# Performance work log

Hardware: AMD Instinct MI355X
Metric: run time of the kernel (lower is better)

## Reference

```python
"""Two-layer chunk-causal hybrid encoder trunk.

Layer 0 (even): one combined input projection feeds two parallel head groups,
  A = forgetting attention (FoX, data-dependent cumulative-sum logit bias, per-frame causal)
  B = chunked attention over own chunk + 8 previous chunks with a learned clipped relative-position bias;
  head outputs are concatenated into one output projection.
Layer 1 (odd): one combined input projection feeds
  C = stick-breaking attention (strictly causal, log-space stick-breaking weights)
  D = multi-head latent attention (low-rank q / kv compression, decoupled rotary key);
  concatenated into one output projection.
Every layer: pre-RMSNorm residual mixer, then pre-RMSNorm residual squared-ReLU MLP. Final RMSNorm.

Inputs: x (BATCH, SEQ, D_MODEL) float32, positions (BATCH, SEQ) int32 (stream frame index).
Output: (BATCH, SEQ, D_MODEL).
"""
import jax, jax.numpy as jnp
from jax import lax
import numpy as np

D_MODEL = 1024
BATCH = 4
SEQ = 4096
DEPTH = 2

CHUNK = 64
QBLOCK = 128
HEAD_DIM = 64
EPS = 1e-6
H_FOX = 8
H_CHK = 8
N_LEFT_CHUNKS = 8
BAND = (N_LEFT_CHUNKS + 1) * CHUNK
REL_CLIP = 256
N_REL = CHUNK - 1 + REL_CLIP + 1
FORGET_BIAS = 3.0
H_SB = 8
H_MLA = 8
Q_LORA = 384
KV_LORA = 256
NOPE_DIM = 64
ROPE_DIM = 32
V_DIM = 64
ROPE_THETA = 10000.0
D_FF = 4 * D_MODEL
N_EVEN = (DEPTH + 1) // 2
N_ODD = DEPTH // 2

W_FOX = H_FOX * HEAD_DIM
W_CHK = H_CHK * HEAD_DIM
W_SB = H_SB * HEAD_DIM
W_MLA = H_MLA * V_DIM
SPLIT_AB = [W_FOX, W_FOX, W_FOX, H_FOX, W_CHK, W_CHK, W_CHK]
SPLIT_CD = [W_SB, W_SB, W_SB, Q_LORA, KV_LORA, ROPE_DIM]
IN_AB = sum(SPLIT_AB)
IN_CD = sum(SPLIT_CD)
MIX_AB = W_FOX + W_CHK
MIX_CD = W_SB + W_MLA


def _split(h, sizes):
    return jnp.split(h, np.cumsum(sizes)[:-1].tolist(), axis=-1)


def rmsnorm(x, g):
    xf = x.astype(jnp.float32)
    y = xf * lax.rsqrt(jnp.mean(xf * xf, axis=-1, keepdims=True) + EPS)
    return (y * g.astype(jnp.float32)).astype(x.dtype)


def rope(x, positions):
    half = ROPE_DIM // 2
    inv_freq = ROPE_THETA ** (-jnp.arange(half, dtype=jnp.float32) / half)
    ang = positions.astype(jnp.float32)[..., None] * inv_freq
    cos = jnp.cos(ang)[:, :, None, :]
    sin = jnp.sin(ang)[:, :, None, :]
    x1 = x[..., :half].astype(jnp.float32)
    x2 = x[..., half:].astype(jnp.float32)
    out = jnp.concatenate([x1 * cos - x2 * sin, x2 * cos + x1 * sin], axis=-1)
    return out.astype(x.dtype)


def _sweep_query_blocks(block_fn, seq):
    out = lax.map(block_fn, jnp.arange(seq // QBLOCK))
    nb, b, qb, h, dv = out.shape
    return jnp.moveaxis(out, 0, 1).reshape(b, nb * qb, h, dv)


def fox_attention(q, k, v, log_f):
    seq = q.shape[1]
    scale = HEAD_DIM ** -0.5
    cum = jnp.transpose(jnp.cumsum(log_f, axis=1), (0, 2, 1))
    k_pos = jnp.arange(seq)

    def block(i):
        start = i * QBLOCK
        qb = lax.dynamic_slice_in_dim(q, start, QBLOCK, axis=1)
        cq = lax.dynamic_slice_in_dim(cum, start, QBLOCK, axis=2)
        q_pos = start + jnp.arange(QBLOCK)
        s = jnp.einsum('bqhd,bkhd->bhqk', qb, k).astype(jnp.float32) * scale
        s = s + cq[..., :, None] - cum[..., None, :]
        mask = k_pos[None, :] <= q_pos[:, None]
        p = jax.nn.softmax(jnp.where(mask, s, -jnp.inf), axis=-1)
        return jnp.einsum('bhqk,bkhd->bqhd', p.astype(v.dtype), v)

    return _sweep_query_blocks(block, seq)


def chunked_relpos_attention(q, k, v, rel_bias):
    b, seq, h, d = q.shape
    nc = seq // CHUNK
    left = N_LEFT_CHUNKS * CHUNK
    scale = HEAD_DIM ** -0.5

    def band(t):
        tp = jnp.pad(t, ((0, 0), (left, 0), (0, 0), (0, 0)))
        tp = tp.reshape(b, nc + N_LEFT_CHUNKS, CHUNK, h, d)
        return jnp.concatenate([tp[:, i:i + nc] for i in range(N_LEFT_CHUNKS + 1)], axis=2)

    kb, vb = band(k), band(v)
    qc = q.reshape(b, nc, CHUNK, h, d)
    rel = np.arange(CHUNK)[:, None] + left - np.arange(BAND)[None, :]
    rel_idx = np.clip(rel, -(CHUNK - 1), REL_CLIP) + (CHUNK - 1)
    bias = rel_bias[:, rel_idx].astype(jnp.float32)
    s = jnp.einsum('bcqhd,bckhd->bhcqk', qc, kb).astype(jnp.float32) * scale
    s = s + bias[None, :, None]
    key_abs = jnp.arange(nc)[:, None] * CHUNK - left + jnp.arange(BAND)[None, :]
    valid = (key_abs >= 0)[None, None, :, None, :]
    p = jax.nn.softmax(jnp.where(valid, s, -jnp.inf), axis=-1)
    out = jnp.einsum('bhcqk,bckhd->bcqhd', p.astype(v.dtype), vb)
    return out.reshape(b, seq, h, d)


def stick_breaking_attention(q, k, v):
    seq = q.shape[1]
    scale = HEAD_DIM ** -0.5
    k_pos = jnp.arange(seq)

    def block(i):
        start = i * QBLOCK
        qb = lax.dynamic_slice_in_dim(q, start, QBLOCK, axis=1)
        q_pos = start + jnp.arange(QBLOCK)
        z = jnp.einsum('bqhd,bkhd->bhqk', qb, k).astype(jnp.float32) * scale
        mask = k_pos[None, :] < q_pos[:, None]
        log_beta = jax.nn.log_sigmoid(z)
        log_keep = jnp.where(mask, jax.nn.log_sigmoid(-z), 0.0)
        suffix = lax.cumsum(log_keep, axis=3, reverse=True) - log_keep
        a = jnp.where(mask, jnp.exp(log_beta + suffix), 0.0)
        return jnp.einsum('bhqk,bkhd->bqhd', a.astype(v.dtype), v)

    return _sweep_query_blocks(block, seq)


def mla_attention(q_nope, q_rope, k_nope, k_rope, v):
    seq = q_nope.shape[1]
    scale = (NOPE_DIM + ROPE_DIM) ** -0.5
    k_chunk = jnp.arange(seq) // CHUNK

    def block(i):
        start = i * QBLOCK
        qn = lax.dynamic_slice_in_dim(q_nope, start, QBLOCK, axis=1)
        qr = lax.dynamic_slice_in_dim(q_rope, start, QBLOCK, axis=1)
        q_chunk = (start + jnp.arange(QBLOCK)) // CHUNK
        s = (jnp.einsum('bqhd,bkhd->bhqk', qn, k_nope)
             + jnp.einsum('bqhr,bkr->bhqk', qr, k_rope)).astype(jnp.float32) * scale
        mask = k_chunk[None, :] <= q_chunk[:, None]
        p = jax.nn.softmax(jnp.where(mask, s, -jnp.inf), axis=-1)
        return jnp.einsum('bhqk,bkhd->bqhd', p.astype(v.dtype), v)

    return _sweep_query_blocks(block, seq)


def even_mixer(h, w_in, b_forget, rel_bias, w_out):
    b, s, _ = h.shape
    qa, ka, va, fa, qb, kb, vb = _split(h @ w_in, SPLIT_AB)
    heads = lambda t, n: t.reshape(b, s, n, HEAD_DIM)
    log_f = jax.nn.log_sigmoid((fa + b_forget).astype(jnp.float32))
    o_a = fox_attention(heads(qa, H_FOX), heads(ka, H_FOX), heads(va, H_FOX), log_f)
    o_b = chunked_relpos_attention(heads(qb, H_CHK), heads(kb, H_CHK), heads(vb, H_CHK), rel_bias)
    o = jnp.concatenate([o_a.reshape(b, s, W_FOX), o_b.reshape(b, s, W_CHK)], axis=-1)
    return o @ w_out


def odd_mixer(h, positions, w_in, q_norm, kv_norm, w_uq, w_ukv, w_out):
    b, s, _ = h.shape
    qc, kc, vc, c_q, c_kv, k_r = _split(h @ w_in, SPLIT_CD)
    heads = lambda t, n, d: t.reshape(b, s, n, d)
    o_c = stick_breaking_attention(heads(qc, H_SB, HEAD_DIM), heads(kc, H_SB, HEAD_DIM), heads(vc, H_SB, HEAD_DIM))
    q_full = heads(rmsnorm(c_q, q_norm) @ w_uq, H_MLA, NOPE_DIM + ROPE_DIM)
    q_nope, q_rope = q_full[..., :NOPE_DIM], rope(q_full[..., NOPE_DIM:], positions)
    kv_full = heads(rmsnorm(c_kv, kv_norm) @ w_ukv, H_MLA, NOPE_DIM + V_DIM)
    k_nope, v_d = kv_full[..., :NOPE_DIM], kv_full[..., NOPE_DIM:]
    k_rope = rope(k_r[:, :, None, :], positions)[:, :, 0, :]
    o_d = mla_attention(q_nope, q_rope, k_nope, k_rope, v_d)
    o = jnp.concatenate([o_c.reshape(b, s, W_SB), o_d.reshape(b, s, W_MLA)], axis=-1)
    return o @ w_out


def squared_relu_mlp(h, w_up, w_down):
    return jnp.square(jax.nn.relu(h @ w_up)) @ w_down


def setup_inputs(seed: int = 0) -> dict:
    key = jax.random.key(seed)
    ks = jax.random.split(key, 20)
    nrm = lambda k, shape, fan_in: jax.random.normal(k, shape, jnp.float32) * fan_in ** -0.5
    gain = lambda k, shape: 1.0 + 0.05 * jax.random.normal(k, shape, jnp.float32)
    x = jax.random.normal(ks[0], (BATCH, SEQ, D_MODEL), jnp.float32)
    offset = jax.random.randint(ks[1], (BATCH, 1), 0, 100000, dtype=jnp.int32)
    positions = offset + jnp.arange(SEQ, dtype=jnp.int32)[None, :]
    return {
        "x": x,
        "positions": positions,
        "norm_mix": gain(ks[2], (DEPTH, D_MODEL)),
        "norm_mlp": gain(ks[3], (DEPTH, D_MODEL)),
        "norm_final": gain(ks[4], (D_MODEL,)),
        "w_in_ab": nrm(ks[5], (N_EVEN, D_MODEL, IN_AB), D_MODEL),
        "b_forget": FORGET_BIAS + 0.5 * jax.random.normal(ks[6], (N_EVEN, H_FOX), jnp.float32),
        "rel_bias": 0.2 * jax.random.normal(ks[7], (N_EVEN, H_CHK, N_REL), jnp.float32),
        "w_out_ab": nrm(ks[8], (N_EVEN, MIX_AB, D_MODEL), MIX_AB),
        "w_in_cd": nrm(ks[9], (N_ODD, D_MODEL, IN_CD), D_MODEL),
        "q_norm": gain(ks[10], (N_ODD, Q_LORA)),
        "kv_norm": gain(ks[11], (N_ODD, KV_LORA)),
        "w_uq": nrm(ks[12], (N_ODD, Q_LORA, H_MLA * (NOPE_DIM + ROPE_DIM)), Q_LORA),
        "w_ukv": nrm(ks[13], (N_ODD, KV_LORA, H_MLA * (NOPE_DIM + V_DIM)), KV_LORA),
        "w_out_cd": nrm(ks[14], (N_ODD, MIX_CD, D_MODEL), MIX_CD),
        "w_up": nrm(ks[15], (DEPTH, D_MODEL, D_FF), D_MODEL),
        "w_down": nrm(ks[16], (DEPTH, D_FF, D_MODEL), D_FF),
    }


def reference(x, positions, norm_mix, norm_mlp, norm_final, w_in_ab, b_forget, rel_bias, w_out_ab,
              w_in_cd, q_norm, kv_norm, w_uq, w_ukv, w_out_cd, w_up, w_down):
    for layer in range(DEPTH):
        h = rmsnorm(x, norm_mix[layer])
        if layer % 2 == 0:
            e = layer // 2
            x = x + even_mixer(h, w_in_ab[e], b_forget[e], rel_bias[e], w_out_ab[e])
        else:
            o = layer // 2
            x = x + odd_mixer(h, positions, w_in_cd[o], q_norm[o], kv_norm[o], w_uq[o], w_ukv[o], w_out_cd[o])
        x = x + squared_relu_mlp(rmsnorm(x, norm_mlp[layer]), w_up[layer], w_down[layer])
    return rmsnorm(x, norm_final)
```

## Files before the change

### kernel.hip

```cpp
#include <hip/hip_runtime.h>
#include <hip/hip_cooperative_groups.h>
#include <cstdio>
#include <cstdint>
#include <cmath>
namespace cg = cooperative_groups;
namespace pg8 {
#define PG8_LAS __attribute__((address_space(3)))
typedef unsigned short bf16_t;
typedef short bf16x8 __attribute__((ext_vector_type(8)));
typedef float f32x4 __attribute__((ext_vector_type(4)));
typedef unsigned u32x4 __attribute__((ext_vector_type(4)));
constexpr int BM = 256, BK = 64, HALF = 128, HTB = HALF * BK * 2  , STAGE_BYTES = 8 * HTB, NXCD = 8, WGM = 8;

__host__ __device__ __forceinline__ int lds_byte(int r, int c) { const int st = (r >> 4) * 2 + (c >> 5), rr = r & 15, cc = c & 31, ob = rr * 64 + cc * 2; return st * 1024 + (ob ^ (((ob >> 9) & 1) << 5)); }
__host__ __device__ __forceinline__ void stage_rc(int b, int& R, int& C) { const int st = b / 1024, sb = b % 1024, swz = sb ^ (((sb >> 9) & 1) << 5); R = (st >> 1) * 16 + swz / 64; C = (st & 1) * 32 + (swz % 64) / 2; }
__host__ __device__ __forceinline__ int perm32(int rho) { const int n = rho >> 4, i = rho & 15; return 8 * (i >> 2) + 4 * n + (i & 3); }

struct Unit { int pm, pn; };
struct Gemm { const bf16_t* A; const bf16_t* Bt; int M, N, K; int lda; };

struct StaticOrder {
    int nM, nN, nwg, G, c;
    __host__ __device__ void init(int M, int N, int G_, int c_) { nM = M / BM; nN = N / BM; nwg = nM * nN; G = G_; c = c_; }
    __host__ __device__ bool next(int i, Unit& u) const {
// ... 170 lines not shown
                for (int ai = 0; ai < 2; ++ai)
#pragma unroll
                    for (int m = 0; m < 4; ++m) { const f32x4 v0 = acc[ai][bj][m][0], v1 = acc[ai][bj][m][1];
                        float s = ((v0[0] * v0[0] + v0[1] * v0[1]) + (v0[2] * v0[2] + v0[3] * v0[3])) + ((v1[0] * v1[0] + v1[1] * v1[1]) + (v1[2] * v1[2] + v1[3] * v1[3]));
                        s += __shfl_xor(s, 16); s += __shfl_xor(s, 32); mx = fmaxf(mx, s); }
                mx = fmaxf(mx, __shfl_xor(mx, 1)); mx = fmaxf(mx, __shfl_xor(mx, 2)); mx = fmaxf(mx, __shfl_xor(mx, 4)); mx = fmaxf(mx, __shfl_xor(mx, 8));
                const int colb = u.pn * BM + bj * HALF + wc * 32 - 512, head = colb >> 6, half = (colb >> 5) & 1, b = u.pm >> 4;
                if (fr == 0 && fq == 0) atomicMax(kn2 + ((b * 8 + head) * 2 + half), __float_as_uint(mx * 1.02f)); }
        }
    }
};

struct EpiStoreCD {
    static constexpr bool PERM = true, AFTER_DRAIN = false;
    bf16_t* O; int ldc; const PG8_LAS float* rstd; float* ssq2; bf16_t* kr; const float* tab; mutable int cnt;
    __device__ __forceinline__ void operator()(const f32x4 (&acc)[2][2][4][2], const Unit& u, int wr, int wc, int fr, int fq) const {
        const int row0 = u.pm * BM + wr * 64 + fr, col0 = u.pn * BM + wc * 32 + 8 * fq;
#pragma unroll
        for (int ai = 0; ai < 2; ++ai)
#pragma unroll
            for (int m = 0; m < 4; ++m) { const int row = row0 + ai * HALF + m * 16; bf16_t* rowp = O + (size_t)row * ldc + col0;
                const float rs = rstd[cnt * 256 + wr * 64 + fr + ai * HALF + m * 16];
#pragma unroll
                for (int bj = 0; bj < 2; ++bj) { const f32x4 v0 = acc[ai][bj][m][0] * rs, v1 = acc[ai][bj][m][1] * rs;
                    u32x4 w; w.x = cvt_pk_bf16(v0[0], v0[1]); w.y = cvt_pk_bf16(v0[2], v0[3]); w.z = cvt_pk_bf16(v1[0], v1[1]); w.w = cvt_pk_bf16(v1[2], v1[3]);
                    *(u32x4*)(rowp + bj * HALF) = w;
                    const int cgp = u.pn * BM + bj * HALF + wc * 32;
                    if (cgp >= 1536 && cgp < 2176) {
                        float s = ((v0[0] * v0[0] + v0[1] * v0[1]) + (v0[2] * v0[2] + v0[3] * v0[3])) + ((v1[0] * v1[0] + v1[1] * v1[1]) + (v1[2] * v1[2] + v1[3] * v1[3]));
                        s += __shfl_xor(s, 16); s += __shfl_xor(s, 32);
                        if (fq == 0) ssq2[(size_t)row * 32 + ((cgp - 1536) >> 5)] = s;
                    } else if (cgp == 2176) {
                        const int i0 = 8 * (fq & 1);
                        const f32x4 c0 = *(const f32x4*)(tab + (size_t)row * 32 + i0), c1 = *(const f32x4*)(tab + (size_t)row * 32 + i0 + 4);
                        const f32x4 s0 = *(const f32x4*)(tab + (size_t)row * 32 + 16 + i0), s1 = *(const f32x4*)(tab + (size_t)row * 32 + 16 + i0 + 4);
                        f32x4 p0, p1;
#pragma unroll
                        for (int e = 0; e < 4; ++e) { p0[e] = __shfl_xor(v0[e], 32); p1[e] = __shfl_xor(v1[e], 32); }
                        f32x4 o0, o1;
                        if (fq < 2) { o0 = v0 * c0 - p0 * s0; o1 = v1 * c1 - p1 * s1; }
                        else        { o0 = v0 * c0 + p0 * s0; o1 = v1 * c1 + p1 * s1; }
                        u32x4 k; k.x = cvt_pk_bf16(o0[0], o0[1]); k.y = cvt_pk_bf16(o0[2], o0[3]); k.z = cvt_pk_bf16(o1[0], o1[1]); k.w = cvt_pk_bf16(o1[2], o1[3]);
                        *(u32x4*)(kr + (size_t)row * 32 + 8 * fq) = k;
                    } } }
        ++cnt;
    }
};
struct EpiResid {
    static constexpr bool PERM = false, AFTER_DRAIN = false;
    const float* base; float* out; int ldc;
    __device__ __forceinline__ void operator()(const f32x4 (&acc)[2][2][4][2], const Unit& u, int wr, int wc, int fr, int fq) const {
        const int row0 = u.pm * BM + wr * 64 + fr, col0 = u.pn * BM + wc * 32 + 4 * fq;
#pragma unroll
        for (int ai = 0; ai < 2; ++ai)
#pragma unroll
            for (int m = 0; m < 4; ++m) { const size_t off = (size_t)(row0 + ai * HALF + m * 16) * ldc + col0;
#pragma unroll
                for (int bj = 0; bj < 2; ++bj)
#pragma unroll
                    for (int n = 0; n < 2; ++n) { const size_t o = off + bj * HALF + n * 16; const f32x4 bs = *(const f32x4*)(base + o); *(f32x4*)(out + o) = bs + acc[ai][bj][m][n]; } }
    }
};

struct EpiResidN {
    static constexpr bool PERM = false, AFTER_DRAIN = false;
    const float* base; float* out; bf16_t* xn; float* ssq; int ldc;
    __device__ __forceinline__ void operator()(const f32x4 (&acc)[2][2][4][2], const Unit& u, int wr, int wc, int fr, int fq) const {
        typedef unsigned u32x2 __attribute__((ext_vector_type(2)));
        const int row0 = u.pm * BM + wr * 64 + fr, col0 = u.pn * BM + wc * 32 + 4 * fq;
#pragma unroll
        for (int ai = 0; ai < 2; ++ai)
#pragma unroll
            for (int m = 0; m < 4; ++m) { const int row = row0 + ai * HALF + m * 16; const size_t off = (size_t)row * ldc + col0; float s = 0.f;
#pragma unroll
                for (int bj = 0; bj < 2; ++bj)
#pragma unroll
                    for (int n = 0; n < 2; ++n) { const size_t o = off + bj * HALF + n * 16; const f32x4 v = *(const f32x4*)(base + o) + acc[ai][bj][m][n]; *(f32x4*)(out + o) = v;
                        u32x2 w; w.x = cvt_pk_bf16(v[0], v[1]); w.y = cvt_pk_bf16(v[2], v[3]); *(u32x2*)(xn + o) = w;
                        s += (v[0] * v[0] + v[1] * v[1]) + (v[2] * v[2] + v[3] * v[3]); }
                s += __shfl_xor(s, 16); s += __shfl_xor(s, 32);
                if (fq == 0) ssq[(size_t)row * 16 + u.pn * 4 + wc] = s; }
    }
};
struct EpiQRope {
    static constexpr bool PERM = false, AFTER_DRAIN = false;
    bf16_t* O; int ldc; const float* tab; const PG8_LAS float* rstd;
    __device__ __forceinline__ void operator()(const f32x4 (&acc)[2][2][4][2], const Unit& u, int wr, int wc, int fr, int fq) const {
        typedef unsigned u32x2 __attribute__((ext_vector_type(2)));
        const int row0 = u.pm * BM + wr * 64 + fr;
#pragma unroll
        for (int ai = 0; ai < 2; ++ai)
#pragma unroll
            for (int m = 0; m < 4; ++m) { const int row = row0 + ai * HALF + m * 16;
                const f32x4 cs = *(const f32x4*)(tab + (size_t)row * 32 + 4 * fq), sn = *(const f32x4*)(tab + (size_t)row * 32 + 16 + 4 * fq);
                const float rs = rstd[wr * 64 + fr + ai * HALF + m * 16];
#pragma unroll
                for (int bj = 0; bj < 2; ++bj) { const int cgp = u.pn * BM + bj * HALF + wc * 32;
                    f32x4 x1 = acc[ai][bj][m][0] * rs, x2 = acc[ai][bj][m][1] * rs;
                    if ((cgp % 96) == 64) { const f32x4 o1 = x1 * cs - x2 * sn, o2 = x2 * cs + x1 * sn; x1 = o1; x2 = o2; }
                    bf16_t* op = O + (size_t)row * ldc + cgp + 4 * fq;
                    u32x2 w1, w2; w1.x = cvt_pk_bf16(x1[0], x1[1]); w1.y = cvt_pk_bf16(x1[2], x1[3]); w2.x = cvt_pk_bf16(x2[0], x2[1]); w2.y = cvt_pk_bf16(x2[2], x2[3]);
                    *(u32x2*)op = w1; *(u32x2*)(op + 16) = w2; }
                asm volatile("" ::: "memory"); }
    }
};
}

#define DI __device__ __forceinline__
#define LAS __attribute__((address_space(3)))
typedef unsigned short bf16_t;
typedef short bf16x8 __attribute__((ext_vector_type(8)));
typedef short s16x4 __attribute__((ext_vector_type(4)));
typedef float f32x4 __attribute__((ext_vector_type(4)));
typedef float f32x16 __attribute__((ext_vector_type(16)));
typedef unsigned u32x4 __attribute__((ext_vector_type(4)));
typedef unsigned u32x2 __attribute__((ext_vector_type(2)));

constexpr int BATCH = 4, SEQ = 4096, DM = 1024, MT = BATCH * SEQ, DFF = 4096;
constexpr int LD_AB = 3072, LD_CD = 2304, NSRC_AB = 3080, NSRC_CD = 2208;
constexpr int NWAVES = 8, NTHREADS = 512;
constexpr float LOG2E = 1.4426950408889634f, LN2 = 0.6931471805599453f, EPS = 1e-6f;
constexpr size_t MiB = 1u << 20;
constexpr size_t WS_WINAB = 0, WS_WOUTAB = 6 * MiB, WS_WINCD = 8 * MiB, WS_WUQ = 13 * MiB, WS_WUKV = 14 * MiB, WS_WOUTCD = 15 * MiB;
constexpr size_t WS_WUP0 = 17 * MiB, WS_WUP1 = 25 * MiB, WS_WDN0 = 33 * MiB, WS_WDN1 = 41 * MiB;
constexpr size_t WS_LOGF = 49 * MiB, WS_CUM = 49 * MiB + 512 * 1024, WS_TAB = 50 * MiB, WS_KR = 52 * MiB, WS_SSQ = 53 * MiB, WS_SSQ2 = 86 * MiB;
constexpr size_t WS_XN = 54 * MiB, WS_CQN = 54 * MiB, WS_CKVN = 66 * MiB, WS_O = 86 * MiB;
constexpr size_t WS_BIG = 118 * MiB, WS_QF = 190 * MiB, WS_KVF = 214 * MiB, WS_CTL = 246 * MiB, CTL_BYTES = 65536, CTL_KN2 = 32768, WS_END = 247 * MiB;
constexpr int LDS_BYTES = 147456, MISC_OFF = 131072 + 320;

DI float bf2f(unsigned short v) { return __uint_as_float((unsigned)v << 16); }
DI unsigned pk2(float lo, float hi) { typedef float f2 __attribute__((ext_vector_type(2))); typedef __bf16 b2 __attribute__((ext_vector_type(2))); f2 v = {lo, hi}; b2 b = __builtin_convertvector(v, b2); return __builtin_bit_cast(unsigned, b); }
DI float wave_sum(float v) {
#pragma unroll
    for (int o = 1; o < 64; o <<= 1) v += __shfl_xor(v, o);
    return v;
}
DI float fexp2(float x) { return __builtin_amdgcn_exp2f(x); }
DI float flog2(float x) { return __builtin_amdgcn_logf(x); }

DI void transpose_item(const float* W, int K, int ldn, int src_col0, bf16_t* WT, int dst_row0, int nblk, LAS float* scr, int item, int lane, const float* gain) {
    const int kb = item / nblk, nb = item % nblk, k0 = 64 * kb, n0 = 32 * nb;
    float wv[32];
#pragma unroll
    for (int i = 0; i < 32; ++i) { const int kk = 2 * i + (lane >> 5); wv[i] = W[(size_t)(k0 + kk) * ldn + src_col0 + n0 + (lane & 31)]; }
    if (gain) {
#pragma unroll
        for (int i = 0; i < 32; ++i) wv[i] *= gain[k0 + 2 * i + (lane >> 5)]; }
#pragma unroll
    for (int i = 0; i < 32; ++i) { const int kk = 2 * i + (lane >> 5); scr[kk * 33 + (lane & 31)] = wv[i]; }
    asm volatile("s_waitcnt lgkmcnt(0)" ::: "memory");
    const int c = lane & 7;
#pragma unroll
    for (int j = 0; j < 4; ++j) { const int n = (lane >> 3) + 8 * j; const LAS float* s = scr + (8 * c) * 33 + n;
        u32x4 o; o.x = pk2(s[0 * 33], s[1 * 33]); o.y = pk2(s[2 * 33], s[3 * 33]); o.z = pk2(s[4 * 33], s[5 * 33]); o.w = pk2(s[6 * 33], s[7 * 33]);
        *(u32x4*)(WT + (size_t)(dst_row0 + n0 + n) * K + k0 + 8 * c) = o; }
    asm volatile("s_waitcnt lgkmcnt(0)" ::: "memory");
}

DI void sincos_d(double a, float& sn, float& cs);
DI float inv_freq_f(int i);
template <bool FA> DI void norm_rows_bf16(const float* src, const float* gain, bf16_t* dst, int gw, int ngw, int lane, const LAS float* wfaT, const float* b_forget, float* logf_out, const int* pos, float* tab) {
    f32x4 g[4];
#pragma unroll
    for (int j = 0; j < 4; ++j) g[j] = ((const f32x4*)gain)[64 * j + lane];
    f32x4 nx[4];
    if (gw < MT) {
#pragma unroll
        for (int j = 0; j < 4; ++j) nx[j] = ((const f32x4*)(src + (size_t)gw * DM) + lane)[64 * j]; }
    for (int row = gw; row < MT; row += ngw) {
        f32x4 v[4]; float s = 0.f;
#pragma unroll
        for (int j = 0; j < 4; ++j) v[j] = nx[j];
        if (row + ngw < MT) {
#pragma unroll
            for (int j = 0; j < 4; ++j) nx[j] = ((const f32x4*)(src + (size_t)(row + ngw) * DM) + lane)[64 * j]; }
#pragma unroll
        for (int j = 0; j < 4; ++j) { s += (v[j].x * v[j].x + v[j].y * v[j].y) + (v[j].z * v[j].z + v[j].w * v[j].w); v[j] = v[j] * g[j]; }
        float a8[8];
        if (FA) {
#pragma unroll
            for (int jj = 0; jj < 8; ++jj) { float a = 0.f;
#pragma unroll
                for (int j = 0; j < 4; ++j) { const f32x4 w = *(const LAS f32x4*)(wfaT + jj * 1024 + 256 * j + 4 * lane); a += (v[j].x * w.x + v[j].y * w.y) + (v[j].z * w.z + v[j].w * w.w); }
                a8[jj] = a; }
        }
        const float rstd = 1.0f / sqrtf(wave_sum(s) * (1.f / DM) + EPS);
        unsigned long long* o8 = (unsigned long long*)(dst + (size_t)row * DM) + lane;
#pragma unroll
        for (int j = 0; j < 4; ++j) { const f32x4 y = v[j] * rstd; o8[64 * j] = (unsigned long long)pk2(y.x, y.y) | ((unsigned long long)pk2(y.z, y.w) << 32); }
        if (FA) {
            float b4[4], c2[2], d;
            { const bool up = (lane & 32) != 0;
#pragma unroll
              for (int i = 0; i < 4; ++i) { const float keep = up ? a8[i + 4] : a8[i], send = up ? a8[i] : a8[i + 4]; b4[i] = keep + __shfl_xor(send, 32); } }
            { const bool up = (lane & 16) != 0;
#pragma unroll
              for (int i = 0; i < 2; ++i) { const float keep = up ? b4[i + 2] : b4[i], send = up ? b4[i] : b4[i + 2]; c2[i] = keep + __shfl_xor(send, 16); } }
            { const bool up = (lane & 8) != 0; const float keep = up ? c2[1] : c2[0], send = up ? c2[0] : c2[1]; d = keep + __shfl_xor(send, 8); }
            d += __shfl_xor(d, 4); d += __shfl_xor(d, 2); d += __shfl_xor(d, 1);
            if ((lane & 7) == 0) { const int j = lane >> 3; const float t = d * rstd + b_forget[j]; const float ls = fminf(t, 0.f) - log1pf(expf(-fabsf(t))); logf_out[(size_t)row * 8 + j] = ls; }
            if (lane < 16) { const float ang = (float)pos[row] * inv_freq_f(lane); float sn, cs; sincos_d((double)ang, sn, cs); tab[(size_t)row * 32 + lane] = cs; tab[(size_t)row * 32 + 16 + lane] = sn; }
        }
    }
}
DI void norm_rows_f32(float* buf, const float* gain, int gw, int ngw, int lane) {
    f32x4 g[4];
#pragma unroll
    for (int j = 0; j < 4; ++j) g[j] = ((const f32x4*)gain)[64 * j + lane];
    for (int row = gw; row < MT; row += ngw) {
        f32x4* xr = (f32x4*)(buf + (size_t)row * DM) + lane;
        f32x4 v[4]; float s = 0.f;
#pragma unroll
        for (int j = 0; j < 4; ++j) { v[j] = xr[64 * j]; s += (v[j].x * v[j].x + v[j].y * v[j].y) + (v[j].z * v[j].z + v[j].w * v[j].w); }
        const float rstd = 1.0f / sqrtf(wave_sum(s) * (1.f / DM) + EPS);
#pragma unroll
        for (int j = 0; j < 4; ++j) xr[64 * j] = v[j] * rstd * g[j];
    }
}

DI void sincos_d(double a, float& sn, float& cs) {
    const double n = rint(a * 0.63661977236758134308);
    const double r = fma(-n, 1.5707963267948966192, a) - n * 6.123233995736766e-17;
    const double r2 = r * r;
    double sp = -2.5052108385441718775e-8; sp = sp * r2 + 2.7557319223985890653e-6; sp = sp * r2 - 1.9841269841269841270e-4; sp = sp * r2 + 8.3333333333333333333e-3; sp = sp * r2 - 1.6666666666666666667e-1; sp = r + r * r2 * sp;
    double cp = 2.0876756987868098979e-9; cp = cp * r2 - 2.7557319223985890653e-7; cp = cp * r2 + 2.4801587301587301587e-5; cp = cp * r2 - 1.3888888888888888889e-3; cp = cp * r2 + 4.1666666666666666667e-2; cp = cp * r2 - 0.5; cp = 1.0 + r2 * cp;
    const int q = (int)((long long)n & 3);
    const double s_ = (q == 0) ? sp : (q == 1) ? cp : (q == 2) ? -sp : -cp;
    const double c_ = (q == 0) ? cp : (q == 1) ? -sp : (q == 2) ? -cp : sp;
    sn = (float)s_; cs = (float)c_;
}
DI float inv_freq_f(int i) {
    float r = 1.0f;
    r = (i == 1) ? 0.56234132519034908f : r;
    r = (i == 2) ? 0.31622776601683794f : r;
    r = (i == 3) ? 0.17782794100389228f : r;
    r = (i == 4) ? 0.1f : r;
    r = (i == 5) ? 0.056234132519034911f : r;
    r = (i == 6) ? 0.031622776601683791f : r;
    r = (i == 7) ? 0.017782794100389229f : r;
    r = (i == 8) ? 0.01f : r;
    r = (i == 9) ? 0.0056234132519034910f : r;
    r = (i == 10) ? 0.0031622776601683794f : r;
    r = (i == 11) ? 0.0017782794100389228f : r;
    r = (i == 12) ? 0.001f : r;
    r = (i == 13) ? 0.00056234132519034907f : r;
    r = (i == 14) ? 0.00031622776601683794f : r;
    r = (i == 15) ? 0.00017782794100389227f : r;
    return r;
}
DI void mla_prep_rows(const bf16_t* PC, const int* pos, const float* q_norm, const float* kv_norm, bf16_t* cqn, bf16_t* ckvn, float* tab, bf16_t* KR, int gw, int ngw, int lane) {
    for (int row = gw; row < MT; row += ngw) {
        const bf16_t* pr = PC + (size_t)row * LD_CD;
        {
            float v[8]; float s = 0.f;
            if (lane < 48) { const u32x4 w = *(const u32x4*)(pr + 1536 + 8 * lane);
#pragma unroll
                for (int e = 0; e < 4; ++e) { v[2 * e] = __uint_as_float(w[e] << 16); v[2 * e + 1] = __uint_as_float(w[e] & 0xffff0000u); s += v[2 * e] * v[2 * e] + v[2 * e + 1] * v[2 * e + 1]; } }
            else {
#pragma unroll
                for (int e = 0; e < 8; ++e) v[e] = 0.f; }
            const float rstd = 1.0f / sqrtf(wave_sum(s) * (1.f / 384.f) + EPS);
            if (lane < 48) { const f32x4 g0 = *(const f32x4*)(q_norm + 8 * lane), g1 = *(const f32x4*)(q_norm + 8 * lane + 4);
                u32x4 o; o.x = pk2(v[0] * rstd * g0.x, v[1] * rstd * g0.y); o.y = pk2(v[2] * rstd * g0.z, v[3] * rstd * g0.w); o.z = pk2(v[4] * rstd * g1.x, v[5] * rstd * g1.y); o.w = pk2(v[6] * rstd * g1.z, v[7] * rstd * g1.w);
                *(u32x4*)(cqn + (size_t)row * 384 + 8 * lane) = o; }
        }
        {
            float v[8]; float s = 0.f;
            if (lane < 32) { const u32x4 w = *(const u32x4*)(pr + 1920 + 8 * lane);
#pragma unroll
                for (int e = 0; e < 4; ++e) { v[2 * e] = __uint_as_float(w[e] << 16); v[2 * e + 1] = __uint_as_float(w[e] & 0xffff0000u); s += v[2 * e] * v[2 * e] + v[2 * e + 1] * v[2 * e + 1]; } }
            else {
#pragma unroll
                for (int e = 0; e < 8; ++e) v[e] = 0.f; }
            const float rstd = 1.0f / sqrtf(wave_sum(s) * (1.f / 256.f) + EPS);
            if (lane < 32) { const f32x4 g0 = *(const f32x4*)(kv_norm + 8 * lane), g1 = *(const f32x4*)(kv_norm + 8 * lane + 4);
                u32x4 o; o.x = pk2(v[0] * rstd * g0.x, v[1] * rstd * g0.y); o.y = pk2(v[2] * rstd * g0.z, v[3] * rstd * g0.w); o.z = pk2(v[4] * rstd * g1.x, v[5] * rstd * g1.y); o.w = pk2(v[6] * rstd * g1.z, v[7] * rstd * g1.w);
                *(u32x4*)(ckvn + (size_t)row * 256 + 8 * lane) = o; }
        }
        if (lane < 16) {
            const float cs = tab[(size_t)row * 32 + lane], sn = tab[(size_t)row * 32 + 16 + lane];
            const float x1 = bf2f(pr[2176 + lane]), x2 = bf2f(pr[2176 + 16 + lane]);
            KR[(size_t)row * 32 + lane] = (bf16_t)(pk2(x1 * cs - x2 * sn, 0.f) & 0xffffu);
            KR[(size_t)row * 32 + 16 + lane] = (bf16_t)(pk2(x2 * cs + x1 * sn, 0.f) & 0xffffu);
        }
    }
}

namespace att {
constexpr int KBUF = 13312, VBUF = 9216;
constexpr int OFF_K = 0, OFF_V = 2 * KBUF, OFF_C = OFF_V + 2 * VBUF, OFF_RB = OFF_C + 512, OFF_FLAG = OFF_RB + 1280, ATT_LDS = OFF_FLAG + 64;
DI f32x16 mfma(bf16x8 a, bf16x8 b, f32x16 c) { return __builtin_amdgcn_mfma_f32_32x32x16_bf16(a, b, c, 0, 0, 0); }
DI int crow(int i, int hh) { return (i & 3) + 8 * (i >> 2) + 4 * hh; }
DI bf16x8 packfrag(const f32x16& p, int s) { u32x4 w; w.x = pk2(p[8 * s], p[8 * s + 1]); w.y = pk2(p[8 * s + 2], p[8 * s + 3]); w.z = pk2(p[8 * s + 4], p[8 * s + 5]); w.w = pk2(p[8 * s + 6], p[8 * s + 7]); return __builtin_bit_cast(bf16x8, w); }
typedef short v4i16_t __attribute__((ext_vector_type(4)));
DI s16x4 vtr(const LAS unsigned char* p) { return __builtin_bit_cast(s16x4, __builtin_amdgcn_ds_read_tr16_b64_v4i16((LAS v4i16_t*)p)); }

struct Lane { int tid, lane, wid, r, hh, q4, p4, blk, srow, sch; };
DI Lane mklane() { Lane L; L.tid = threadIdx.x; L.lane = L.tid & 63; L.wid = __builtin_amdgcn_readfirstlane(L.tid >> 6); L.r = L.lane & 31; L.hh = L.lane >> 5;
    const int i16 = L.lane & 15; L.q4 = i16 >> 2; L.p4 = i16 & 3; L.blk = (L.lane >> 4) & 1; L.srow = L.tid >> 3; L.sch = L.tid & 7; return L; }
// ... 389 lines not shown
    const int vcu = (G % 8 == 0) ? (bx % 8) * (G / 8) + bx / 8 : bx;
    const int gw = vcu * NWAVES + wave, ngw = G * NWAVES;
    unsigned char* ws = P.ws;
    bf16_t* WinAB = (bf16_t*)(ws + WS_WINAB); bf16_t* WoutAB = (bf16_t*)(ws + WS_WOUTAB); bf16_t* WinCD = (bf16_t*)(ws + WS_WINCD);
    bf16_t* Wuq = (bf16_t*)(ws + WS_WUQ); bf16_t* Wukv = (bf16_t*)(ws + WS_WUKV); bf16_t* WoutCD = (bf16_t*)(ws + WS_WOUTCD);
    bf16_t* Wup0 = (bf16_t*)(ws + WS_WUP0); bf16_t* Wup1 = (bf16_t*)(ws + WS_WUP1); bf16_t* Wdn0 = (bf16_t*)(ws + WS_WDN0); bf16_t* Wdn1 = (bf16_t*)(ws + WS_WDN1);
    float* LOGF = (float*)(ws + WS_LOGF); float* CUM = (float*)(ws + WS_CUM); float* TAB = (float*)(ws + WS_TAB); bf16_t* KR = (bf16_t*)(ws + WS_KR); float* SSQ = (float*)(ws + WS_SSQ); float* SSQ2 = (float*)(ws + WS_SSQ2); unsigned* KN2 = (unsigned*)(ws + WS_CTL + CTL_KN2);
    bf16_t* XN = (bf16_t*)(ws + WS_XN); bf16_t* CQN = (bf16_t*)(ws + WS_CQN); bf16_t* CKVN = (bf16_t*)(ws + WS_CKVN); bf16_t* OB = (bf16_t*)(ws + WS_O);
    bf16_t* BIG = (bf16_t*)(ws + WS_BIG); bf16_t* QF = (bf16_t*)(ws + WS_QF); bf16_t* KVF = (bf16_t*)(ws + WS_KVF);
    cg::grid_group grid = cg::this_grid();
    volatile LAS unsigned* MISC = (volatile LAS unsigned*)(lds + MISC_OFF);
    if (tid < 32) MISC[tid] = 0u;
    __syncthreads();
    XcdBarrier bar; bar.bar = (unsigned*)(ws + WS_CTL); bar.x = 0; bar.st = nullptr;
    if (P.coop) bar = xcd_barrier_post((unsigned*)(ws + WS_CTL), MISC + 8);
    const int lo = P.ph_lo, hi = P.ph_hi;
#ifndef PHMASK
#define PHMASK 0x1ffff
#endif
#define IN(k) (((PHMASK >> (k)) & 1) && lo <= (k) && (k) < hi)
#ifndef REPMASK
#define REPMASK 0
#endif
#define REP(k) ((REPMASK >> (k)) & 1)
#ifndef REPKMASK
#define REPKMASK 0
#endif
#define REPK(k) ((REPKMASK >> (k)) & 1)
#define SEAM(k) do { if (P.coop && (k) + 1 < hi) { if (P.coop == 2) grid.sync(); else xcd_barrier(bar); } } while (0)

    if (IN(0)) {
        LAS float* scr = (LAS float*)(lds + wave * 8704);
        for (int it = gw; ; it += ngw) {
            int r = it; bool hit = false;
#define TR(W, K, LDN, C0, NC, WT, R0, GN) if (!hit) { const int n_it = ((K) / 64) * ((NC) / 32); if (r < n_it) { transpose_item((W), (K), (LDN), (C0), (WT), (R0), (NC) / 32, scr, r, lane, (GN)); hit = true; } else r -= n_it; }
            TR(P.w_in_ab, 1024, NSRC_AB, 0, 1536, WinAB, 0, nullptr)
            TR(P.w_in_ab, 1024, NSRC_AB, 1544, 1536, WinAB, 1536, nullptr)
            TR(P.w_out_ab, 1024, 1024, 0, 1024, WoutAB, 0, nullptr)
            TR(P.w_in_cd, 1024, NSRC_CD, 0, NSRC_CD, WinCD, 0, P.norm_mix + DM)
            TR(P.w_up, 1024, 4096, 0, 4096, Wup0, 0, P.norm_mlp)
            TR(P.w_down, 4096, 1024, 0, 1024, Wdn0, 0, nullptr)
#undef TR
            if (!hit) break;
        }
        for (int i = (vcu * NTHREADS + tid); i < 96 * 1024 / 8; i += G * NTHREADS) ((u32x4*)(WinCD + (size_t)2208 * 1024))[i] = (u32x4){0u, 0u, 0u, 0u};
        __syncthreads();
        LAS float* wfaT = (LAS float*)lds;
        for (int i = tid; i < 8192; i += NTHREADS) { const int k = i >> 3, j = i & 7; wfaT[j * 1024 + k] = P.w_in_ab[(size_t)k * NSRC_AB + 1536 + j]; }
        __syncthreads();
        norm_rows_bf16<true>(P.x, P.norm_mix, XN, gw, ngw, lane, wfaT, P.b_forget, LOGF, P.pos, TAB);
        __syncthreads();
        SEAM(0);
    }
    if (IN(1)) {
        if (vcu < 32) {
            const int b = vcu >> 3, h = vcu & 7; LAS float* sc = (LAS float*)lds;
            float v[8]; float run = 0.f;
#pragma unroll
            for (int e = 0; e < 8; ++e) { run += LOGF[((size_t)b * SEQ + tid * 8 + e) * 8 + h]; v[e] = run; }
            sc[tid] = run; __syncthreads();
            for (int off = 1; off < NTHREADS; off <<= 1) { const float add = (tid >= off) ? sc[tid - off] : 0.f; __syncthreads(); sc[tid] += add; __syncthreads(); }
            const float base = sc[tid] - run;
#pragma unroll
            for (int e = 0; e < 8; ++e) CUM[(size_t)(b * 8 + h) * SEQ + tid * 8 + e] = base + v[e];
            __syncthreads();
        }
        pg8::Gemm g{XN, WinAB, MT, LD_AB, DM}; pg8::StaticOrder S; S.init(MT, LD_AB, G, bx);
        pg8::EpiStoreAB E{BIG, LD_AB, KN2};
        pg8::gemm_phase<pg8::EpiStoreAB, pg8::StaticOrder, true, true>(lds, g, S, E);
        SEAM(1);
    }
    if (IN(2)) {
        const int bh = vcu >> 3, s = vcu & 7, b = bh >> 3, h = bh & 7;
        for (int rep = 0; rep <= REPK(2); ++rep) {
            att::fox_unit(lds, BIG, CUM, KN2, OB, b, h, 15 - s);
            att::fox_unit(lds, BIG, CUM, KN2, OB, b, h, s);
            att::chk_unit(lds, BIG, P.rel_bias, OB, b, h, 2 * s);
            att::chk_unit(lds, BIG, P.rel_bias, OB, b, h, 2 * s + 1);
        }
        SEAM(2);
    }
    if (IN(3)) {
        pg8::Gemm g{OB, WoutAB, MT, DM, DM}; pg8::StaticOrder S; S.init(MT, DM, G, bx);
        pg8::EpiResidN E{P.x, P.out, XN, SSQ, DM};
        pg8::gemm_phase<pg8::EpiResidN, pg8::StaticOrder, true, true>(lds, g, S, E);
        SEAM(3);
    }
    if (IN(5)) {
        pg8::Gemm g{XN, Wup0, MT, DFF, DM}; pg8::StaticOrder S; S.init(MT, DFF, G, bx);
        rstd_prepass(lds, S, SSQ, tid);
        pg8::EpiStore<1, 1> E{BIG, DFF, (const LAS float*)(lds + RSTD_OFF), 0};
        pg8::gemm_phase<pg8::EpiStore<1, 1>, pg8::StaticOrder, true, true>(lds, g, S, E);
        SEAM(5);
    }
    if (IN(6)) {
        pg8::Gemm g{BIG, Wdn0, MT, DM, DFF}; pg8::StaticOrder S; S.init(MT, DM, G, bx);
        pg8::EpiResidN E{P.out, P.out, XN, SSQ, DM};
        pg8::gemm_phase<pg8::EpiResidN, pg8::StaticOrder, true, true>(lds, g, S, E);
        SEAM(6);
    }
    if (IN(8)) {
        pg8::Gemm g{XN, WinCD, MT, LD_CD, DM}; pg8::StaticOrder S; S.init(MT, LD_CD, G, bx);
        rstd_prepass(lds, S, SSQ, tid);
        pg8::EpiStoreCD E{BIG, LD_CD, (const LAS float*)(lds + RSTD_OFF), SSQ2, KR, TAB, 0};
        pg8::gemm_phase<pg8::EpiStoreCD, pg8::StaticOrder, true, true>(lds, g, S, E);
        if (G == 256 ? bx >= 64 : true) {
            const int nidle = (G == 256) ? 192 : G, iw = ((G == 256) ? bx - 64 : bx) * NWAVES + wave;
            LAS float* scr = (LAS float*)(lds + wave * 8704);
            for (int it = iw; ; it += nidle * NWAVES) {
                int r = it; bool hit = false;
#define TR(W, K, LDN, C0, NC, WT, R0, GN) if (!hit) { const int n_it = ((K) / 64) * ((NC) / 32); if (r < n_it) { transpose_item((W), (K), (LDN), (C0), (WT), (R0), (NC) / 32, scr, r, lane, (GN)); hit = true; } else r -= n_it; }
                TR(P.w_uq, 384, 768, 0, 768, Wuq, 0, P.q_norm)
                TR(P.w_ukv, 256, 1024, 0, 1024, Wukv, 0, P.kv_norm)
                TR(P.w_out_cd, 1024, 1024, 0, 1024, WoutCD, 0, nullptr)
                TR(P.w_up + (size_t)1024 * 4096, 1024, 4096, 0, 4096, Wup1, 0, P.norm_mlp + DM)
                TR(P.w_down + (size_t)4096 * 1024, 4096, 1024, 0, 1024, Wdn1, 0, nullptr)
#undef TR
                if (!hit) break;
            }
        }
        SEAM(8);
    }
    if (IN(10)) {
#ifndef P10SEL
#define P10SEL 3
#endif
        { pg8::Gemm g{BIG + 1536, Wuq, MT, 768, 384 + P.pad, LD_CD};
          pg8::StaticOrder S; S.init(MT, 768, G, bx);
          rstd_prepass_lr(lds, S, SSQ2, 0, 3, 1.0f / 384.0f, tid);
          pg8::EpiQRope E{QF, 768, TAB, (const LAS float*)(lds + RSTD_OFF)};
          pg8::gemm_phase<pg8::EpiQRope, pg8::StaticOrder, true, true>(lds, g, S, E); }
        { pg8::Gemm g{BIG + 1920, Wukv, MT, 1024, 256 + P.pad, LD_CD}; pg8::StaticOrder S; S.init(MT, 1024, G, bx);
          rstd_prepass_lr(lds, S, SSQ2, 12, 2, 1.0f / 256.0f, tid);
          pg8::EpiStore<0, 1> E{KVF, 1024, (const LAS float*)(lds + RSTD_OFF), 0};
          pg8::gemm_phase<pg8::EpiStore<0, 1>, pg8::StaticOrder, true, true>(lds, g, S, E); }
        SEAM(10);
    }
    if (IN(11)) {
        const int bh = vcu >> 3, s = vcu & 7, b = bh >> 3, h = bh & 7;
        for (int rep = 0; rep <= REPK(11); ++rep) {
            att::mla_unit(lds, QF, KVF, KR, OB, b, h, 15 - s);
            att::mla_unit(lds, QF, KVF, KR, OB, b, h, s);
            att::sb_unit(lds, BIG, OB, b, h, 15 - s);
            att::sb_unit(lds, BIG, OB, b, h, s);
        }
        SEAM(11);
    }
    if (IN(12)) {
        pg8::Gemm g{OB, WoutCD, MT, DM, DM}; pg8::StaticOrder S; S.init(MT, DM, G, bx);
        pg8::EpiResidN E{P.out, P.out, XN, SSQ, DM};
        pg8::gemm_phase<pg8::EpiResidN, pg8::StaticOrder, true, true>(lds, g, S, E);
        SEAM(12);
    }
    if (IN(14)) {
        pg8::Gemm g{XN, Wup1, MT, DFF, DM}; pg8::StaticOrder S; S.init(MT, DFF, G, bx);
        rstd_prepass(lds, S, SSQ, tid);
        pg8::EpiStore<1, 1> E{BIG, DFF, (const LAS float*)(lds + RSTD_OFF), 0};
        pg8::gemm_phase<pg8::EpiStore<1, 1>, pg8::StaticOrder, true, true>(lds, g, S, E);
        SEAM(14);
    }
    if (IN(15)) {
        pg8::Gemm g{BIG, Wdn1, MT, DM, DFF}; pg8::StaticOrder S; S.init(MT, DM, G, bx);
        pg8::EpiResid E{P.out, P.out, DM};
        pg8::gemm_phase<pg8::EpiResid, pg8::StaticOrder, true, true>(lds, g, S, E);
        SEAM(15);
    }
    if (IN(16)) { norm_rows_f32(P.out, P.norm_final, gw, ngw, lane); }
#undef IN
#undef SEAM
}

#ifndef MK_MULTI_LAUNCH
#define MK_MULTI_LAUNCH 0
#endif
extern "C" void kernel_launch(void* const* d_in, const int* in_sizes, int n_in, void* d_out, int out_size, void* d_ws, size_t ws_size, hipStream_t stream) {
    static int grid = 0;
    if (grid == 0) {
        if (n_in != 17 || out_size != MT * DM || ws_size < WS_END) { fprintf(stderr, "kernel_launch: unexpected problem (n_in %d out %d ws %zu)\n", n_in, out_size, ws_size); grid = -1; return; }
        int dev = 0, cus = 0, per_cu = 0;
        hipGetDevice(&dev); hipDeviceGetAttribute(&cus, hipDeviceAttributeMultiprocessorCount, dev);
        if (hipFuncSetAttribute((const void*)fwd_kernel, hipFuncAttributeMaxDynamicSharedMemorySize, LDS_BYTES) != hipSuccess) { fprintf(stderr, "kernel_launch: hipFuncSetAttribute failed\n"); grid = -1; return; }
        if (hipOccupancyMaxActiveBlocksPerMultiprocessor(&per_cu, (const void*)fwd_kernel, NTHREADS, LDS_BYTES) != hipSuccess || per_cu < 1) { fprintf(stderr, "kernel_launch: occupancy query says %d\n", per_cu); per_cu = 1; }
        (void)hipGetLastError();
        grid = cus;
        if (grid != 256) fprintf(stderr, "kernel_launch: note: %d CUs\n", grid);
    }
    if (grid < 0) return;
    Params p{};
    p.x = (const float*)d_in[0]; p.pos = (const int*)d_in[1]; p.norm_mix = (const float*)d_in[2]; p.norm_mlp = (const float*)d_in[3]; p.norm_final = (const float*)d_in[4];
    p.w_in_ab = (const float*)d_in[5]; p.b_forget = (const float*)d_in[6]; p.rel_bias = (const float*)d_in[7]; p.w_out_ab = (const float*)d_in[8];
    p.w_in_cd = (const float*)d_in[9]; p.q_norm = (const float*)d_in[10]; p.kv_norm = (const float*)d_in[11]; p.w_uq = (const float*)d_in[12]; p.w_ukv = (const float*)d_in[13]; p.w_out_cd = (const float*)d_in[14];
    p.w_up = (const float*)d_in[15]; p.w_down = (const float*)d_in[16];
    p.out = (float*)d_out; p.ws = (unsigned char*)d_ws;
    if (hipMemsetAsync((char*)d_ws + WS_CTL, 0, CTL_BYTES, stream) != hipSuccess) { fprintf(stderr, "kernel_launch: hipMemsetAsync failed\n"); return; }
#if MK_MULTI_LAUNCH
    for (int ph = 0; ph < N_PHASES; ++ph) {
        p.ph_lo = ph; p.ph_hi = ph + 1; p.coop = 0;
        hipLaunchKernelGGL(fwd_kernel, dim3(grid), dim3(NTHREADS), LDS_BYTES, stream, p);
        if (REP(ph)) hipLaunchKernelGGL(fwd_kernel, dim3(grid), dim3(NTHREADS), LDS_BYTES, stream, p);
    }
#else
    p.ph_lo = 0; p.ph_hi = N_PHASES; p.coop = 1;
    void* args[] = {&p};
    hipError_t e = hipLaunchCooperativeKernel((const void*)fwd_kernel, dim3(grid), dim3(NTHREADS), args, LDS_BYTES, stream);
    if (e != hipSuccess) fprintf(stderr, "cooperative launch failed: %s (grid %d)\n", hipGetErrorString(e), grid);
#endif
}
```

Baseline: 1.272 ms.

## Keep residual stream in bf16 instead of fp32 across layers

Residual-add epilogues no longer read and write the fp32 output buffer. They now read the residual base from the bf16 normalized-input buffer (or from fp32 x for the first add) and write only bf16 plus row sum-of-squares. The final RMSNorm reads the bf16 residual and writes fp32 output. This cuts fp32 residual traffic in four GEMM epilogues, at the cost of rounding the residual stream to bf16 at every layer, which loses accuracy. It also relies on PERM column ordering matching the bf16 layout.

```diff
diff --git a/kernel.hip b/kernel.hip
--- a/kernel.hip
+++ b/kernel.hip
@@ -276,6 +276,30 @@
                 if (fq == 0) ssq[(size_t)row * 16 + u.pn * 4 + wc] = s; }
     }
 };
+
+template <int BASEF32> struct EpiResidB {
+    static constexpr bool PERM = true, AFTER_DRAIN = false;
+    const float* basef; bf16_t* xn; float* ssq; int ldc;
+    __device__ __forceinline__ void operator()(const f32x4 (&acc)[2][2][4][2], const Unit& u, int wr, int wc, int fr, int fq) const {
+        const int row0 = u.pm * BM + wr * 64 + fr, col0 = u.pn * BM + wc * 32 + 8 * fq;
+#pragma unroll
+        for (int ai = 0; ai < 2; ++ai)
+#pragma unroll
+            for (int m = 0; m < 4; ++m) { const int row = row0 + ai * HALF + m * 16; const size_t off = (size_t)row * ldc + col0; float s = 0.f;
+#pragma unroll
+                for (int bj = 0; bj < 2; ++bj) { const size_t o = off + bj * HALF; f32x4 b0, b1;
+                    if (BASEF32) { b0 = *(const f32x4*)(basef + o); b1 = *(const f32x4*)(basef + o + 4); }
+                    else { const u32x4 w = *(const u32x4*)(xn + o);
+                        b0[0] = __uint_as_float(w.x << 16); b0[1] = __uint_as_float(w.x & 0xffff0000u); b0[2] = __uint_as_float(w.y << 16); b0[3] = __uint_as_float(w.y & 0xffff0000u);
+                        b1[0] = __uint_as_float(w.z << 16); b1[1] = __uint_as_float(w.z & 0xffff0000u); b1[2] = __uint_as_float(w.w << 16); b1[3] = __uint_as_float(w.w & 0xffff0000u); }
+                    const f32x4 v0 = acc[ai][bj][m][0] + b0, v1 = acc[ai][bj][m][1] + b1;
+                    u32x4 w; w.x = cvt_pk_bf16(v0[0], v0[1]); w.y = cvt_pk_bf16(v0[2], v0[3]); w.z = cvt_pk_bf16(v1[0], v1[1]); w.w = cvt_pk_bf16(v1[2], v1[3]);
+                    *(u32x4*)(xn + o) = w;
+                    s += ((v0[0] * v0[0] + v0[1] * v0[1]) + (v0[2] * v0[2] + v0[3] * v0[3])) + ((v1[0] * v1[0] + v1[1] * v1[1]) + (v1[2] * v1[2] + v1[3] * v1[3])); }
+                s += __shfl_xor(s, 16); s += __shfl_xor(s, 32);
+                if (fq == 0) ssq[(size_t)row * 16 + u.pn * 4 + wc] = s; }
+    }
+};
 struct EpiQRope {
     static constexpr bool PERM = false, AFTER_DRAIN = false;
     bf16_t* O; int ldc; const float* tab; const PG8_LAS float* rstd;
@@ -397,18 +421,21 @@
         }
     }
 }
-DI void norm_rows_f32(float* buf, const float* gain, int gw, int ngw, int lane) {
+DI void norm_rows_final(const bf16_t* xb, float* out, const float* gain, int gw, int ngw, int lane) {
     f32x4 g[4];
 #pragma unroll
-    for (int j = 0; j < 4; ++j) g[j] = ((const f32x4*)gain)[64 * j + lane];
+    for (int hf = 0; hf < 2; ++hf) { g[2 * hf] = *(const f32x4*)(gain + 512 * hf + 8 * lane); g[2 * hf + 1] = *(const f32x4*)(gain + 512 * hf + 8 * lane + 4); }
     for (int row = gw; row < MT; row += ngw) {
-        f32x4* xr = (f32x4*)(buf + (size_t)row * DM) + lane;
         f32x4 v[4]; float s = 0.f;
 #pragma unroll
-        for (int j = 0; j < 4; ++j) { v[j] = xr[64 * j]; s += (v[j].x * v[j].x + v[j].y * v[j].y) + (v[j].z * v[j].z + v[j].w * v[j].w); }
+        for (int hf = 0; hf < 2; ++hf) { const u32x4 w = *(const u32x4*)(xb + (size_t)row * DM + 512 * hf + 8 * lane);
+            v[2 * hf][0] = __uint_as_float(w.x << 16); v[2 * hf][1] = __uint_as_float(w.x & 0xffff0000u); v[2 * hf][2] = __uint_as_float(w.y << 16); v[2 * hf][3] = __uint_as_float(w.y & 0xffff0000u);
+            v[2 * hf + 1][0] = __uint_as_float(w.z << 16); v[2 * hf + 1][1] = __uint_as_float(w.z & 0xffff0000u); v[2 * hf + 1][2] = __uint_as_float(w.w << 16); v[2 * hf + 1][3] = __uint_as_float(w.w & 0xffff0000u); }
+#pragma unroll
+        for (int j = 0; j < 4; ++j) s += (v[j].x * v[j].x + v[j].y * v[j].y) + (v[j].z * v[j].z + v[j].w * v[j].w);
         const float rstd = 1.0f / sqrtf(wave_sum(s) * (1.f / DM) + EPS);
 #pragma unroll
-        for (int j = 0; j < 4; ++j) xr[64 * j] = v[j] * rstd * g[j];
+        for (int hf = 0; hf < 2; ++hf) { float* op = out + (size_t)row * DM + 512 * hf + 8 * lane; *(f32x4*)op = v[2 * hf] * rstd * g[2 * hf]; *(f32x4*)(op + 4) = v[2 * hf + 1] * rstd * g[2 * hf + 1]; }
     }
 }
 
@@ -964,8 +991,8 @@
     }
     if (IN(3)) {
         pg8::Gemm g{OB, WoutAB, MT, DM, DM}; pg8::StaticOrder S; S.init(MT, DM, G, bx);
-        pg8::EpiResidN E{P.x, P.out, XN, SSQ, DM};
-        pg8::gemm_phase<pg8::EpiResidN, pg8::StaticOrder, true, true>(lds, g, S, E);
+        pg8::EpiResidB<1> E{P.x, XN, SSQ, DM};
+        pg8::gemm_phase<pg8::EpiResidB<1>, pg8::StaticOrder, true, true>(lds, g, S, E);
         SEAM(3);
     }
     if (IN(5)) {
@@ -977,8 +1004,8 @@
     }
     if (IN(6)) {
         pg8::Gemm g{BIG, Wdn0, MT, DM, DFF}; pg8::StaticOrder S; S.init(MT, DM, G, bx);
-        pg8::EpiResidN E{P.out, P.out, XN, SSQ, DM};
-        pg8::gemm_phase<pg8::EpiResidN, pg8::StaticOrder, true, true>(lds, g, S, E);
+        pg8::EpiResidB<0> E{nullptr, XN, SSQ, DM};
+        pg8::gemm_phase<pg8::EpiResidB<0>, pg8::StaticOrder, true, true>(lds, g, S, E);
         SEAM(6);
     }
     if (IN(8)) {
@@ -1030,8 +1057,8 @@
     }
     if (IN(12)) {
         pg8::Gemm g{OB, WoutCD, MT, DM, DM}; pg8::StaticOrder S; S.init(MT, DM, G, bx);
-        pg8::EpiResidN E{P.out, P.out, XN, SSQ, DM};
-        pg8::gemm_phase<pg8::EpiResidN, pg8::StaticOrder, true, true>(lds, g, S, E);
+        pg8::EpiResidB<0> E{nullptr, XN, SSQ, DM};
+        pg8::gemm_phase<pg8::EpiResidB<0>, pg8::StaticOrder, true, true>(lds, g, S, E);
         SEAM(12);
     }
     if (IN(14)) {
@@ -1043,11 +1070,11 @@
     }
     if (IN(15)) {
         pg8::Gemm g{BIG, Wdn1, MT, DM, DFF}; pg8::StaticOrder S; S.init(MT, DM, G, bx);
-        pg8::EpiResid E{P.out, P.out, DM};
-        pg8::gemm_phase<pg8::EpiResid, pg8::StaticOrder, true, true>(lds, g, S, E);
+        pg8::EpiResidB<0> E{nullptr, XN, SSQ, DM};
+        pg8::gemm_phase<pg8::EpiResidB<0>, pg8::StaticOrder, true, true>(lds, g, S, E);
         SEAM(15);
     }
-    if (IN(16)) { norm_rows_f32(P.out, P.norm_final, gw, ngw, lane); }
+    if (IN(16)) { norm_rows_final(XN, P.out, P.norm_final, gw, ngw, lane); }
 #undef IN
 #undef SEAM
 }
```

Result: faster. 1.168 ms (-8.1%).
